# Performance work log

Hardware: AMD Instinct MI355X
Metric: run time of the kernel (lower is better)

## Reference

```python
import jax, jax.numpy as jnp
from jax import lax

D_MODEL = 2048
BATCH = 8
SEQ = 2048
DEPTH = 2

GRID_W = 64
CTX_LEN = 256
N_EVEN = (DEPTH + 1) // 2
N_ODD = DEPTH // 2
EPS = 1e-6
N_MOD = 6
D_FF = 4 * D_MODEL

HEAD_DIM = 128
NA_HEADS = 8
NA_WIDTH = NA_HEADS * HEAD_DIM
NA_KR = 8
NA_KC = 16
LRU_WIDTH = D_MODEL - NA_WIDTH
LRU_BLOCKS = 8
LRU_BLOCK = LRU_WIDTH // LRU_BLOCKS
LRU_C = 8.0
CONV_W = 4
CONV_PAD_LO = 2
AB_IN = 3 * NA_WIDTH + 2 * LRU_WIDTH
MIX_WIDTH = NA_WIDTH + LRU_WIDTH

MLA_HEADS = 16
Q_LORA = 512
KV_LORA = 512
NOPE_DIM = 128
ROPE_DIM = 64
V_DIM = 128
ROPE_BASE = 10000.0
Q_BLOCK = 128
NEG_INF = -1e30


def rms_norm(x, gain):
    x32 = x.astype(jnp.float32)
    y = x32 * lax.rsqrt(jnp.mean(jnp.square(x32), axis=-1, keepdims=True) + EPS)
    return (y * gain.astype(jnp.float32)).astype(x.dtype)


def modulate(h, shift, scale):
    return h * (1.0 + scale) + shift


def split_heads(t, n_heads):
    b, n, _ = t.shape
    return t.reshape(b, n, n_heads, -1).transpose(0, 2, 1, 3)


def merge_heads(t):
    b, h, n, d = t.shape
    return t.transpose(0, 2, 1, 3).reshape(b, n, h * d)


def softmax_attend(q, k, v, scale):
    s = jnp.einsum("bhqd,bhkd->bhqk", q, k).astype(jnp.float32) * scale
    p = jax.nn.softmax(s, axis=-1).astype(v.dtype)
    return jnp.einsum("bhqk,bhkd->bhqd", p, v)


def blocked_attend(q, k, v, scale):
    b, h, n, d = q.shape
    nb = n // Q_BLOCK
    qb = q.reshape(b, h, nb, Q_BLOCK, d).transpose(2, 0, 1, 3, 4)
    ob = lax.map(lambda qi: softmax_attend(qi, k, v, scale), qb)
    return ob.transpose(1, 2, 0, 3, 4).reshape(b, h, n, -1)


def squared_relu_mlp(h, w1, w2):
    return jnp.square(jax.nn.relu(h @ w1)) @ w2


def rope_tables(n):
    pos = jnp.arange(n)
    row = (pos // GRID_W).astype(jnp.float32)
    col = (pos % GRID_W).astype(jnp.float32)
    axis_dim = ROPE_DIM // 2
    inv = jnp.power(ROPE_BASE, -jnp.arange(0, axis_dim, 2, dtype=jnp.float32) / axis_dim)
    ang = jnp.stack([row[:, None] * inv, col[:, None] * inv], axis=1)
    return jnp.cos(ang), jnp.sin(ang)


def apply_rope(t, cos, sin):
    t32 = t.astype(jnp.float32).reshape(t.shape[:-1] + (2, 2, ROPE_DIM // 4))
    x1, x2 = t32[..., 0, :], t32[..., 1, :]
    out = jnp.stack([x1 * cos - x2 * sin, x1 * sin + x2 * cos], axis=-2)
    return out.reshape(t.shape).astype(t.dtype)


def neighbourhood_attention(q, k, v, q_c, k_c, v_c, rpb):
    b, h, s, d = q.shape
    rows = s // GRID_W
    kr = min(NA_KR, rows)
    scale = d ** -0.5
    r = jnp.arange(rows)
    row_start = jnp.clip(r - kr // 2, 0, rows - kr)
    row_idx = row_start[:, None] + jnp.arange(kr)[None, :]
    col = jnp.arange(GRID_W)
    col_start = jnp.clip(col - NA_KC // 2, 0, GRID_W - NA_KC)
    col_ok = (col[None, :] >= col_start[:, None]) & (col[None, :] < col_start[:, None] + NA_KC)
    dr = row_idx - r[:, None] + (NA_KR - 1)
    dc = jnp.clip(col[None, :] - col[:, None], -(NA_KC - 1), NA_KC - 1) + (NA_KC - 1)
    bias = rpb[:, dr[:, None, :, None], dc[None, :, None, :]]

    qg = q.reshape(b, h, rows, GRID_W, d)
    kg = k.reshape(b, h, rows, GRID_W, d)
    vg = v.reshape(b, h, rows, GRID_W, d)
    k_win = jnp.take(kg, row_idx, axis=2)
    v_win = jnp.take(vg, row_idx, axis=2)
    s_win = (jnp.einsum("bhrqd,bhrkcd->bhrqkc", qg, k_win).astype(jnp.float32) * scale
             + bias[None].astype(jnp.float32))
    s_win = jnp.where(col_ok[:, None, :], s_win, NEG_INF)
    s_ctx = jnp.einsum("bhrqd,bhnd->bhrqn", qg, k_c).astype(jnp.float32) * scale
    n_win = kr * GRID_W
    s_all = jnp.concatenate([s_win.reshape(b, h, rows, GRID_W, n_win), s_ctx], axis=-1)
    p = jax.nn.softmax(s_all, axis=-1).astype(v.dtype)
    p_win = p[..., :n_win].reshape(b, h, rows, GRID_W, kr, GRID_W)
    p_ctx = p[..., n_win:]
    o = (jnp.einsum("bhrqkc,bhrkcd->bhrqd", p_win, v_win)
         + jnp.einsum("bhrqn,bhnd->bhrqd", p_ctx, v_c))
    o_lat = o.reshape(b, h, s, d)
    o_ctx = None if q_c is None else softmax_attend(q_c, k_c, v_c, scale)
    return o_lat, o_ctx


def depthwise_conv(x, w, bias):
    n = x.shape[1]
    xp = jnp.pad(x, ((0, 0), (CONV_PAD_LO, CONV_W - 1 - CONV_PAD_LO), (0, 0)))
    y = bias
    for tap in range(CONV_W):
        y = y + xp[:, tap:tap + n] * w[tap]
    return y


def rglru_coeffs(xc, wa, ba, wx, bx, lam):
    b, n, _ = xc.shape
    xb = xc.reshape(b, n, LRU_BLOCKS, LRU_BLOCK)
    gate_r = jax.nn.sigmoid(jnp.einsum("btni,nij->btnj", xb, wa).reshape(b, n, -1) + ba)
    gate_i = jax.nn.sigmoid(jnp.einsum("btni,nij->btnj", xb, wx).reshape(b, n, -1) + bx)
    log_a = -LRU_C * gate_r.astype(jnp.float32) * jax.nn.softplus(-lam.astype(jnp.float32))
    a = jnp.exp(log_a)
    u = jnp.sqrt(-jnp.expm1(2.0 * log_a)) * (gate_i * xc).astype(jnp.float32)
    return a, u


def linear_scan(a, u, reverse):
    def combine(left, right):
        a_l, u_l = left
        a_r, u_r = right
        return a_l * a_r, a_r * u_l + u_r
    _, hs = lax.associative_scan(combine, (a, u), reverse=reverse, axis=1)
    return hs


def bidirectional_rglru(u_lat, u_ctx, conv_w, conv_b, wa, ba, wx, bx, lam, want_ctx):
    xc_l = depthwise_conv(u_lat, conv_w, conv_b)
    xc_c = depthwise_conv(u_ctx, conv_w, conv_b)
    outs_l, outs_c = [], []
    for d, rev in ((0, False), (1, True)):
        a_c, v_c = rglru_coeffs(xc_c, wa[d], ba[d], wx[d], bx[d], lam[d])
        h_c = linear_scan(a_c, v_c, rev)
        end = 0 if rev else -1
        h0 = h_c[:, end]
        a_l, v_l = rglru_coeffs(xc_l, wa[d], ba[d], wx[d], bx[d], lam[d])
        start = -1 if rev else 0
        v_l = v_l.at[:, start].add(a_l[:, start] * h0)
        outs_l.append(linear_scan(a_l, v_l, rev))
        outs_c.append(h_c)
    y_lat = (outs_l[0] + outs_l[1]).astype(u_lat.dtype)
    y_ctx = (outs_c[0] + outs_c[1]).astype(u_ctx.dtype) if want_ctx else None
    return y_lat, y_ctx


def na_rglru_mixer(h_lat, h_ctx, w_in, w_out, rpb, conv_w, conv_b, wa, ba, wx, bx, lam, want_ctx):
    cuts = [NA_WIDTH, 2 * NA_WIDTH, 3 * NA_WIDTH, 3 * NA_WIDTH + LRU_WIDTH]
    q_l, k_l, v_l, u_l, g_l = jnp.split(h_lat @ w_in, cuts, axis=-1)
    w_q, w_k, w_v, w_u, w_g = jnp.split(w_in, cuts, axis=1)
    k_c, v_c, u_c = h_ctx @ w_k, h_ctx @ w_v, h_ctx @ w_u
    q_c = split_heads(h_ctx @ w_q, NA_HEADS) if want_ctx else None
    na_l, na_c = neighbourhood_attention(
        split_heads(q_l, NA_HEADS), split_heads(k_l, NA_HEADS), split_heads(v_l, NA_HEADS),
        q_c, split_heads(k_c, NA_HEADS), split_heads(v_c, NA_HEADS), rpb)
    r_l, r_c = bidirectional_rglru(u_l, u_c, conv_w, conv_b, wa, ba, wx, bx, lam, want_ctx)
    y_lat = jnp.concatenate([merge_heads(na_l), r_l * jax.nn.gelu(g_l)], axis=-1) @ w_out
    y_ctx = None
    if want_ctx:
        y_ctx = jnp.concatenate([merge_heads(na_c), r_c * jax.nn.gelu(h_ctx @ w_g)], axis=-1) @ w_out
    return y_lat, y_ctx


def mla_queries(h, w_dq, q_norm, w_uq, rope):
    q = split_heads(rms_norm(h @ w_dq, q_norm) @ w_uq, MLA_HEADS)
    if rope is not None:
        q = jnp.concatenate([q[..., :NOPE_DIM], apply_rope(q[..., NOPE_DIM:], *rope)], axis=-1)
    return q


def mla_keys_values(h, w_dkv, kv_norm, w_ukv, rope):
    p = h @ w_dkv
    c_kv, k_pe = p[..., :KV_LORA], p[..., KV_LORA:]
    kv = split_heads(rms_norm(c_kv, kv_norm) @ w_ukv, MLA_HEADS)
    k_nope, v = kv[..., :NOPE_DIM], kv[..., NOPE_DIM:]
    k_pe = k_pe[:, None]
    if rope is not None:
        k_pe = apply_rope(k_pe, *rope)
    k = jnp.concatenate([k_nope, jnp.broadcast_to(k_pe, k_nope.shape[:-1] + (ROPE_DIM,))], axis=-1)
    return k, v


def mla_mixer(h_lat, h_ctx, w_dq, w_dkv, q_norm, w_uq, kv_norm, w_ukv, w_o, want_ctx):
    scale = (NOPE_DIM + ROPE_DIM) ** -0.5
    rope = rope_tables(h_lat.shape[1])
    q_l = mla_queries(h_lat, w_dq, q_norm, w_uq, rope)
    k_l, v_l = mla_keys_values(h_lat, w_dkv, kv_norm, w_ukv, rope)
    k_c, v_c = mla_keys_values(h_ctx, w_dkv, kv_norm, w_ukv, None)
    k_all = jnp.concatenate([k_l, k_c], axis=2)
    v_all = jnp.concatenate([v_l, v_c], axis=2)
    y_lat = merge_heads(blocked_attend(q_l, k_all, v_all, scale)) @ w_o
    y_ctx = None
    if want_ctx:
        q_c = mla_queries(h_ctx, w_dq, q_norm, w_uq, None)
        y_ctx = merge_heads(softmax_attend(q_c, k_c, v_c, scale)) @ w_o
    return y_lat, y_ctx


def _dense(key, shape, fan_in, gain=1.0):
    return gain * jax.random.normal(key, shape, jnp.float32) * fan_in ** -0.5


def _normal(key, shape, std=1.0):
    return std * jax.random.normal(key, shape, jnp.float32)


def setup_inputs(seed: int = 0) -> dict:
    key = jax.random.key(seed)
    ks = jax.random.split(key, 28)
    D = D_MODEL
    a_base = jax.random.uniform(ks[19], (N_EVEN, 2, LRU_WIDTH), jnp.float32, 0.9, 0.999) ** (1.0 / LRU_C)
    return {
        "x": _normal(ks[0], (BATCH, SEQ, D)),
        "c": _normal(ks[1], (BATCH, D)),
        "ctx": _normal(ks[2], (BATCH, CTX_LEN, D)),
        "c_ctx": _normal(ks[3], (D,)),
        "mod_w": _dense(ks[4], (DEPTH, D, N_MOD * D), D, 0.5),
        "mod_b": _normal(ks[5], (DEPTH, N_MOD * D), 0.02),
        "norm_mix": 1.0 + _normal(ks[6], (DEPTH, D), 0.02),
        "norm_mlp": 1.0 + _normal(ks[7], (DEPTH, D), 0.02),
        "mlp_w1": _dense(ks[8], (DEPTH, D, D_FF), D),
        "mlp_w2": _dense(ks[9], (DEPTH, D_FF, D), D_FF),
        "ab_w_in": _dense(ks[10], (N_EVEN, D, AB_IN), D),
        "ab_w_out": _dense(ks[11], (N_EVEN, MIX_WIDTH, D), MIX_WIDTH),
        "na_rpb": _normal(ks[12], (N_EVEN, NA_HEADS, 2 * NA_KR - 1, 2 * NA_KC - 1), 0.1),
        "lru_conv_w": _dense(ks[13], (N_EVEN, CONV_W, LRU_WIDTH), CONV_W),
        "lru_conv_b": _normal(ks[14], (N_EVEN, LRU_WIDTH), 0.02),
        "lru_wa": _dense(ks[15], (N_EVEN, 2, LRU_BLOCKS, LRU_BLOCK, LRU_BLOCK), LRU_BLOCK),
        "lru_ba": _normal(ks[16], (N_EVEN, 2, LRU_WIDTH), 0.02),
        "lru_wx": _dense(ks[17], (N_EVEN, 2, LRU_BLOCKS, LRU_BLOCK, LRU_BLOCK), LRU_BLOCK),
        "lru_bx": _normal(ks[18], (N_EVEN, 2, LRU_WIDTH), 0.02),
# ... rest of the reference not shown
```

## Files before the change

### kernel.hip

```cpp
#include <hip/hip_runtime.h>
#include <hip/hip_cooperative_groups.h>
#include <cstdio>
#include <cmath>
#include <cstdint>
namespace cg = cooperative_groups;

#define LAS __attribute__((address_space(3)))
typedef unsigned short bf16_t;
typedef short bf16x8 __attribute__((ext_vector_type(8)));
typedef short s16x4 __attribute__((ext_vector_type(4)));
typedef float f32x4 __attribute__((ext_vector_type(4)));
typedef float f32x2 __attribute__((ext_vector_type(2)));
typedef float f32x16 __attribute__((ext_vector_type(16)));
typedef unsigned u32x4 __attribute__((ext_vector_type(4)));
typedef unsigned u32x2 __attribute__((ext_vector_type(2)));

constexpr int DM = 2048, NBATCH = 8, SEQ = 2048, CTXL = 256, ML = NBATCH * SEQ, MC = NBATCH * CTXL, MT = ML + MC;
constexpr int DFF = 8192, ABIN = 5120, NMOD6 = 6 * DM;
constexpr int LDS_BYTES = 155648;

constexpr size_t OFF_WIN  = 0;
constexpr size_t OFF_WOUT = OFF_WIN  + (size_t)5120 * 2048 * 2;
constexpr size_t OFF_W1   = OFF_WOUT + (size_t)2048 * 2048 * 2;
constexpr size_t OFF_W2   = OFF_W1   + (size_t)2 * 8192 * 2048 * 2;
// ... 366 lines not shown
#define MASK(P0, P1, t) do { if constexpr (MODE == 0) { if ((t) >= J.nA) { const int _w = (t) - J.nA; const int _kr = J.lo + _w; \
      if (_w < J.nwin && _kr >= rs && _kr < rs + 8) { const float* _tr = tab + (_kr - rq + 7) * 31 + 15 - qc; \
        _Pragma("unroll") for (int r = 0; r < 16; ++r) { const int kc0 = crow(r, hi); \
          const float b0 = _tr[kc0], b1 = _tr[kc0 + 32]; \
          P0[r] = ((unsigned)(kc0 - cs_) < 16u) ? P0[r] + b0 : -1e30f; P1[r] = ((unsigned)(kc0 + 32 - cs_) < 16u) ? P1[r] + b1 : -1e30f; } } \
      else { _Pragma("unroll") for (int r = 0; r < 16; ++r) { P0[r] = -1e30f; P1[r] = -1e30f; } } } } } while (0)
  f32x16 pA0, pA1, pB0, pB1; float mnA, mnB, alA, alB; bf16x8 pa0, pa1, pa2, pa3; const int NT = J.NT;
  SLOAD(0); SWAIT(); SWRITE(0); __syncthreads();
  qkt<DQK>(pA0, pA1, K_lds, qr, ql, r32, hi); MASK(pA0, pA1, 0); partialSM(pA0, pA1, m_reg, mnA, alA, C, THRS);
  SLOAD(1);
  SWAIT(); SWRITE(1); __syncthreads();
  for (int j = 1; j + 1 < NT; j += 2) {
    SBAR(); qkt<DQK>(pB0, pB1, K_lds + SHM_K, qr, ql, r32, hi);
    finishSM(pA0, pA1, alA, l_reg, pa0, pa1, pa2, pa3); SBAR();
    SLOAD(j + 1); SBAR();
    pv_d0(o, vb0, pa0, pa1, pa2, pa3); MASK(pB0, pB1, j); partialSM(pB0, pB1, m_reg, mnB, alB, C, THRS);
    __syncthreads(); SWAIT(); SWRITE(0);
    RESC(alB); __syncthreads();
    SBAR(); qkt<DQK>(pA0, pA1, K_lds, qr, ql, r32, hi);
    finishSM(pB0, pB1, alB, l_reg, pa0, pa1, pa2, pa3); SBAR();
    SLOAD(j + 2); SBAR();
    pv_d0(o, vb0 + (int)SHM_V, pa0, pa1, pa2, pa3); MASK(pA0, pA1, j + 1); partialSM(pA0, pA1, m_reg, mnA, alA, C, THRS);
    __syncthreads(); SWAIT(); SWRITE(1);
    RESC(alA); __syncthreads();
  }
  SBAR(); qkt<DQK>(pB0, pB1, K_lds + SHM_K, qr, ql, r32, hi);
  finishSM(pA0, pA1, alA, l_reg, pa0, pa1, pa2, pa3); SBAR();
  pv_d0(o, vb0, pa0, pa1, pa2, pa3); MASK(pB0, pB1, NT - 1); partialSM(pB0, pB1, m_reg, mnB, alB, C, THRS);
  __syncthreads(); RESC(alB);
  finishSM(pB0, pB1, alB, l_reg, pa0, pa1, pa2, pa3); SBAR();
  pv_d0(o, vb0 + (int)SHM_V, pa0, pa1, pa2, pa3);
  if (hi == 0) li_l[r32] = l_reg; asm volatile("s_waitcnt lgkmcnt(0)" ::: "memory");
  float rli[16];
#pragma unroll
  for (int r = 0; r < 16; ++r) rli[r] = __builtin_amdgcn_rcpf(li_l[crow(r, hi)]);
  bf16_t* Ow = J.Ob + (size_t)(wid * QBLK) * J.ldo;
#pragma unroll
  for (int r = 0; r < 16; ++r) { const int orow = crow(r, hi);
#pragma unroll
    for (int d0 = 0; d0 < 4; ++d0) Ow[(size_t)orow * J.ldo + d0 * 32 + r32] = (bf16_t)(cvt_pk_bf16(o[d0][r] * rli[r], 0.f) & 0xffffu); }
#undef TROW
#undef SLOAD
#undef SWRITE
#undef SWAIT
#undef RESC
#undef MASK
}
}

__constant__ int XJOB[11][6] = {
  {10, 0, 2048, 5120, 0, 0},
  {11, 0, 2048, 2048, 0, 640},
  {8, 0, 2048, 8192, 0, 896},
  {9, 0, 8192, 2048, 0, 1920},
  {20, 0, 2048, 512, 0, 2944},
  {21, 0, 2048, 576, 512, 3008},
  {8, 2048 * 8, 2048, 8192, 0, 3088},
  {9, 8192 * 2, 8192, 2048, 0, 4112},
  {23, 0, 512, 3072, 0, 5136},
  {25, 0, 512, 4096, 0, 5232},
  {26, 0, 2048, 2048, 0, 5360},
};
constexpr int N_XT = 5616, N_EARLY = 3088, N_GEMV = 192;

__device__ __forceinline__ size_t xjob_dst(int j) {
  switch (j) {
    case 0: return OFF_WIN; case 1: return OFF_WOUT; case 2: return OFF_W1; case 3: return OFF_W2;
    case 4: return OFF_WD; case 5: return OFF_WD; case 6: return OFF_W1 + (size_t)8192 * 2048 * 2; case 7: return OFF_W2 + (size_t)2048 * 8192 * 2;
    case 8: return OFF_WUQ; case 9: return OFF_WUKV; default: return OFF_WO;
  }
}

__device__ __forceinline__ void xpose_tile(const Params& p, int tt, float* fs, int tid) {
  int j = 0;
#pragma unroll
  for (int q = 1; q < 11; ++q) if (tt >= XJOB[q][5]) j = q;
  const int K = XJOB[j][2], N = XJOB[j][3], tl = tt - XJOB[j][5];
  const int tilesN = (N + 127) / 128; const int tk = tl / tilesN, tn = tl % tilesN;
  const float* src = p.in[XJOB[j][0]] + (size_t)XJOB[j][1] * 1024;
  bf16_t* dst = (bf16_t*)(p.ws + xjob_dst(j)) + (size_t)XJOB[j][4] * K;
  const int k0 = tk * 128, n0 = tn * 128;
  { const int nn = (tid & 31) * 4, kr = tid >> 5; f32x4 v[8];
#pragma unroll
    for (int q = 0; q < 8; ++q) v[q] = (n0 + nn < N) ? *(const f32x4*)(src + (size_t)(k0 + kr + 16 * q) * N + n0 + nn) : (f32x4){0.f, 0.f, 0.f, 0.f};
#pragma unroll
    for (int q = 0; q < 8; ++q) { float* d = fs + (kr + 16 * q) * 129 + nn; d[0] = v[q][0]; d[1] = v[q][1]; d[2] = v[q][2]; d[3] = v[q][3]; } }
  __syncthreads();
  { const int nl = tid >> 4, kc = (tid & 15) * 8;
#pragma unroll
    for (int q = 0; q < 4; ++q) { const int n = nl + 32 * q;
      if (n0 + n < N) { float e[8];
#pragma unroll
        for (int i = 0; i < 8; ++i) e[i] = fs[(kc + i) * 129 + n];
        u32x4 w; w.x = cvt_pk_bf16(e[0], e[1]); w.y = cvt_pk_bf16(e[2], e[3]); w.z = cvt_pk_bf16(e[4], e[5]); w.w = cvt_pk_bf16(e[6], e[7]);
        *(u32x4*)(dst + (size_t)(n0 + n) * K + k0 + kc) = w; } } }
}
__device__ __forceinline__ void xpose_deferred(const Params& p, char* shm, int lo, int hi, int c0) {
  if ((int)blockIdx.x < c0) return;
  const int tid = otid();
  for (int t = lo + (int)blockIdx.x - c0; t < hi; t += (int)gridDim.x - c0) { __syncthreads(); xpose_tile(p, N_EARLY + t, (float*)shm, tid); }
}

__device__ __forceinline__ void phase0(const Params& p, char* shm) {
  const int tid = otid();
  float* fs = (float*)shm;
  bool cond_ready = false;
  const int n_xt0 = (gridDim.x == 256) ? N_EARLY : N_XT;
  const int T0_TOTAL = N_GEMV + n_xt0 + 8 + 1 + 1;
  for (int task = blockIdx.x; task < T0_TOTAL; task += gridDim.x) {
    __syncthreads();
    if (task < N_GEMV) {
      float* condS = fs;
      float* red = fs + 9 * 2048;
      if (!cond_ready) {
        for (int i = tid; i < 9 * 2048; i += 512) { const int r = i >> 11, k = i & 2047; const float v = r < 8 ? p.in[1][r * 2048 + k] : p.in[3][k]; condS[i] = v / (1.f + __expf(-v)); }
        cond_ready = true;
        __syncthreads();
      }
      const int l = task / 96, col0 = (task % 96) * 128;
      const int cp = (tid & 63) * 2, ks = tid >> 6;
      const float* W = p.in[4] + ((size_t)l * 2048 + ks * 256) * NMOD6 + col0 + cp;
      float a0[9], a1[9];
#pragma unroll
      for (int r = 0; r < 9; ++r) { a0[r] = 0.f; a1[r] = 0.f; }
      for (int k = 0; k < 256; k += 8) {
        f32x2 w[8];
#pragma unroll
        for (int u = 0; u < 8; ++u) w[u] = *(const f32x2*)(W + (size_t)(k + u) * NMOD6);
#pragma unroll
        for (int u = 0; u < 8; ++u) {
#pragma unroll
          for (int r = 0; r < 9; ++r) { const float cv = condS[r * 2048 + ks * 256 + k + u]; a0[r] = fmaf(cv, w[u].x, a0[r]); a1[r] = fmaf(cv, w[u].y, a1[r]); }
        }
      }
#pragma unroll
      for (int r = 0; r < 9; ++r) { red[(ks * 9 + r) * 128 + cp] = a0[r]; red[(ks * 9 + r) * 128 + cp + 1] = a1[r]; }
      __syncthreads();
      float* modv = (float*)(p.ws + OFF_MODV);
      for (int i = tid; i < 9 * 128; i += 512) { const int r = i >> 7, c = i & 127; float s = 0.f;
#pragma unroll
        for (int q = 0; q < 8; ++q) s += red[(q * 9 + r) * 128 + c];
        modv[((size_t)l * 9 + r) * NMOD6 + col0 + c] = s + p.in[5][(size_t)l * NMOD6 + col0 + c]; }
    } else if (task < N_GEMV + n_xt0) {
      xpose_tile(p, task - N_GEMV, fs, tid);
    } else if (task < N_GEMV + n_xt0 + 8) {
      const int blk = task - (N_GEMV + n_xt0);
      bf16_t* WL = (bf16_t*)(p.ws + OFF_WL) + (size_t)blk * 512 * 128;
      for (int i = tid; i < 512 * 128; i += 512) { const int n = i >> 7, k = i & 127; const int d = n >> 8, g = (n >> 7) & 1, jj = n & 127;
        const float v = (g ? p.in[17] : p.in[15])[(((size_t)d * 8 + blk) * 128 + k) * 128 + jj];
        WL[i] = (bf16_t)(cvt_pk_bf16(v, 0.f) & 0xffffu); }
    } else if (task == N_GEMV + n_xt0 + 8) {
      u32x4* z = (u32x4*)(p.ws + OFF_WD + (size_t)1088 * 2048 * 2);
      for (int i = tid; i < 192 * 2048 * 2 / 16; i += 512) z[i] = (u32x4){0u, 0u, 0u, 0u};
    } else {
      float* rt = (float*)(p.ws + OFF_ROPE);
      for (int i = tid; i < 1024; i += 512) { const int pos = i >> 4, f = i & 15; const float ang = (float)pos * p.inv[f]; rt[2 * i] = cosf(ang); rt[2 * i + 1] = sinf(ang); }
    }
  }
}

template <int MODE, bool FIX, bool LAT_F32, bool CTX_F32>
__device__ __forceinline__ void norm_rows(const void* src_lat, const void* src_ctx, int nrows, const float* gain, const float* shift, const float* scale, void* dst,
                                          bf16_t* xfix = nullptr, const float* part = nullptr) {
  const int tid_ = otid(); const int lane = tid_ & 63, wv = tid_ >> 6;
  f32x4 g[4][2];
#pragma unroll
  for (int i = 0; i < 4; ++i) { g[i][0] = *(const f32x4*)(gain + i * 512 + lane * 8); g[i][1] = *(const f32x4*)(gain + i * 512 + lane * 8 + 4); }
  for (int row = blockIdx.x * 8 + wv; row < nrows; row += gridDim.x * 8) {
    f32x4 v[4][2];
    const bool islat = row < ML;
    const bool f32src = islat ? LAT_F32 : CTX_F32;
    const void* sp = islat ? src_lat : src_ctx;
    if (f32src) { const float* s = (const float*)sp + (size_t)row * DM + lane * 8;
#pragma unroll
      for (int i = 0; i < 4; ++i) { v[i][0] = *(const f32x4*)(s + i * 512); v[i][1] = *(const f32x4*)(s + i * 512 + 4); } }
    else { const bf16_t* s = (const bf16_t*)sp + (size_t)row * DM + lane * 8;
#pragma unroll
      for (int i = 0; i < 4; ++i) { const u32x4 w = *(const u32x4*)(s + i * 512);
        v[i][0] = (f32x4){bflo(w.x), bfhi(w.x), bflo(w.y), bfhi(w.y)}; v[i][1] = (f32x4){bflo(w.z), bfhi(w.z), bflo(w.w), bfhi(w.w)}; } }
    if constexpr (FIX) { if (!islat) {
      const float* pp = part + (size_t)(row - ML) * DM + lane * 8;
#pragma unroll
      for (int q = 0; q < 4; ++q)
#pragma unroll
        for (int i = 0; i < 4; ++i) { v[i][0] += *(const f32x4*)(pp + (size_t)q * MC * DM + i * 512); v[i][1] += *(const f32x4*)(pp + (size_t)q * MC * DM + i * 512 + 4); }
// ... 50 lines not shown
      const u32x4 qw = *(const u32x4*)(s + lane * 8);
      float q[8] = {bflo(qw.x), bfhi(qw.x), bflo(qw.y), bfhi(qw.y), bflo(qw.z), bfhi(qw.z), bflo(qw.w), bfhi(qw.w)};
      float ssq = 0.f;
#pragma unroll
      for (int i = 0; i < 8; ++i) ssq += q[i] * q[i];
      ssq = wave_sum(ssq);
      const float rstd = rsqrtf(ssq * (1.f / 512.f) + 1e-6f); u32x4 w;
      w.x = cvt_pk_bf16(q[0] * rstd * gq[0], q[1] * rstd * gq[1]); w.y = cvt_pk_bf16(q[2] * rstd * gq[2], q[3] * rstd * gq[3]);
      w.z = cvt_pk_bf16(q[4] * rstd * gq[4], q[5] * rstd * gq[5]); w.w = cvt_pk_bf16(q[6] * rstd * gq[6], q[7] * rstd * gq[7]);
      *(u32x4*)(QN + (size_t)row * 512 + lane * 8) = w;
    }
    {
      const int l8 = lane & 7;
      const u32x4 kw = *(const u32x4*)(s + 1024 + l8 * 8);
      float k[8] = {bflo(kw.x), bfhi(kw.x), bflo(kw.y), bfhi(kw.y), bflo(kw.z), bfhi(kw.z), bflo(kw.w), bfhi(kw.w)};
      float o[8];
      if (row < ML) {
        const int tok = row & 2047; const int ax = l8 >> 2, half = (l8 >> 1) & 1; const int pos = ax == 0 ? (tok >> 6) : (tok & 63);
        const float* cs = rope + (size_t)(pos * 16 + (l8 & 1) * 8) * 2;
#pragma unroll
        for (int i = 0; i < 8; ++i) { const float other = __shfl_xor(k[i], 2, 64); const float co = cs[2 * i], si = cs[2 * i + 1];
          o[i] = half == 0 ? (k[i] * co - other * si) : (other * si + k[i] * co); }
      } else {
#pragma unroll
        for (int i = 0; i < 8; ++i) o[i] = k[i];
      }
      if (lane < 8) { u32x4 w; w.x = cvt_pk_bf16(o[0], o[1]); w.y = cvt_pk_bf16(o[2], o[3]); w.z = cvt_pk_bf16(o[4], o[5]); w.w = cvt_pk_bf16(o[6], o[7]);
        *(u32x4*)(KPE + (size_t)row * 64 + lane * 8) = w; }
    }
  }
}

constexpr int XCP = 136;
template <int REV, int EMIT>
__device__ __forceinline__ void lru_dir(const LAS bf16_t* XC, LAS float* HF, const bf16x8 (&Wr)[4], const bf16x8 (&Wi)[4], float ba, float bx, float sp8,
                                        float& carry, float& Atot, int tid, int wv, int fr, int fq, const LAS bf16_t* GE, bf16_t* Op,
                                        unsigned* SDp, const unsigned (&sd)[8][4]) {
  const int lane = fq * 16 + fr;
#pragma unroll
  for (int mm = 0; mm < 8; ++mm) {
    const int m = REV ? 7 - mm : mm;
    float av[4], uv[4];
    if constexpr (EMIT == 0) {
      f32x4 gr = {0.f, 0.f, 0.f, 0.f}, gi = {0.f, 0.f, 0.f, 0.f};
#pragma unroll
      for (int ks = 0; ks < 4; ++ks) {
        const bf16x8 a = *(const LAS bf16x8*)(XC + (16 * m + fr) * XCP + ks * 32 + fq * 8);
        gr = __builtin_amdgcn_mfma_f32_16x16x32_bf16(a, Wr[ks], gr, 0, 0, 0);
        gi = __builtin_amdgcn_mfma_f32_16x16x32_bf16(a, Wi[ks], gi, 0, 0, 0);
      }
#pragma unroll
      for (int j = 0; j < 4; ++j) {
        const float xc = bf2f(XC[(16 * m + 4 * fq + j) * XCP + 16 * wv + fr]);
        const float r = __builtin_amdgcn_rcpf(1.f + __builtin_amdgcn_exp2f(fmaf(gr[j], -1.4426950408889634f, ba)));
        const float ig = __builtin_amdgcn_rcpf(1.f + __builtin_amdgcn_exp2f(fmaf(gi[j], -1.4426950408889634f, bx)));
        const float la = -sp8 * r;
        const float a = __builtin_amdgcn_exp2f(la);
        av[j] = a;
        uv[j] = __builtin_amdgcn_sqrtf(fmaf(-a, a, 1.f)) * (ig * xc);
        SDp[(size_t)(16 * m + 4 * fq + j) * 1024] = cvt_pk_bf16(la, uv[j]);
      }
    } else {
#pragma unroll
      for (int j = 0; j < 4; ++j) { av[j] = __builtin_amdgcn_exp2f(bflo(sd[m][j])); uv[j] = bfhi(sd[m][j]); }
    }
    float s[4], P[4];
    if (!REV) { s[0] = uv[0]; P[0] = av[0];
#pragma unroll
      for (int j = 1; j < 4; ++j) { s[j] = fmaf(av[j], s[j - 1], uv[j]); P[j] = av[j] * P[j - 1]; } }
    else { s[3] = uv[3]; P[3] = av[3];
#pragma unroll
      for (int j = 2; j >= 0; --j) { s[j] = fmaf(av[j], s[j + 1], uv[j]); P[j] = av[j] * P[j + 1]; } }
    float A = REV ? P[0] : P[3], U = REV ? s[0] : s[3];
    { const int src = REV ? lane + 16 : lane - 16; const float Ap = __shfl(A, src & 63, 64), Up = __shfl(U, src & 63, 64);
      const bool on = REV ? (fq <= 2) : (fq >= 1); if (on) { U = fmaf(A, Up, U); A = A * Ap; } }
    { const int src = REV ? lane + 32 : lane - 32; const float Ap = __shfl(A, src & 63, 64), Up = __shfl(U, src & 63, 64);
      const bool on = REV ? (fq <= 1) : (fq >= 2); if (on) { U = fmaf(A, Up, U); A = A * Ap; } }
    float Ae, Ue;
    { const int src = REV ? lane + 16 : lane - 16; Ae = __shfl(A, src & 63, 64); Ue = __shfl(U, src & 63, 64);
      const bool first = REV ? (fq == 3) : (fq == 0); if (first) { Ae = 1.f; Ue = 0.f; } }
    const float cr = fmaf(Ae, carry, Ue);
    if (EMIT == 1) {
#pragma unroll
      for (int j = 0; j < 4; ++j) HF[(m * 4 + j) * 512 + tid] = fmaf(P[j], cr, s[j]);
    }
    if (EMIT == 2) {
#pragma unroll
      for (int j = 0; j < 4; ++j) { const float hsum = HF[(m * 4 + j) * 512 + tid] + fmaf(P[j], cr, s[j]);
        const int tl = 16 * m + 4 * fq + j;
        const float ge = bf2f(GE[tl * XCP + 16 * wv + fr]);
        Op[(size_t)tl * DM] = (bf16_t)(cvt_pk_bf16(hsum * ge, 0.f) & 0xffffu); }
    }
    const int lastl = REV ? fr : 48 + fr;
    const float At = __shfl(A, lastl, 64), Ut = __shfl(U, lastl, 64);
    carry = fmaf(At, carry, Ut); Atot *= At;
  }
}

template <int PASS>
__device__ __forceinline__ void lru_task(const Params& p, int task, char* shm) {
  const int tid = otid(), lane = tid & 63, wv = tid >> 6, fr = lane & 15, fq = lane >> 4;
  const int ci = task % 18, blk = (task / 18) & 7, b = task / 144;
  const bf16_t* P = (const bf16_t*)(p.ws + OFF_P);
  LAS bf16_t* XC = (LAS bf16_t*)shm;
  LAS float* HF = (LAS float*)(shm + 128 * XCP * 2);
  LAS bf16_t* GE = (LAS bf16_t*)(shm + 128 * XCP * 2 + 32 * 512 * 4);
  const int L = ci < 2 ? 256 : 2048, tl0 = ci < 2 ? ci * 128 : (ci - 2) * 128;
  const size_t rowbase = ci < 2 ? (size_t)ML + b * 256 : (size_t)b * 2048;
  const int ch = blk * 128 + 16 * wv + fr;
  unsigned* SD0 = (unsigned*)(p.ws + OFF_X) + (rowbase + tl0) * 1024 + ch;
  unsigned* SD1 = SD0 + (size_t)MT * 1024;
  float* LS = (float*)(p.ws + OFF_LSUM) + (size_t)((b * 8 + blk) * 18) * 2 * 128 * 2;
  bf16_t* Op = (bf16_t*)(p.ws + OFF_MIX) + (rowbase + tl0) * DM + 1024 + ch;
  __syncthreads();
  if constexpr (PASS == 1) {
    {
      const int cg = tid & 15; const int ch0 = blk * 128 + cg * 8;
      float cw[4][8], cb[8];
#pragma unroll
      for (int e = 0; e < 8; ++e) { cb[e] = p.in[14][ch0 + e];
#pragma unroll
        for (int tp = 0; tp < 4; ++tp) cw[tp][e] = p.in[13][tp * 1024 + ch0 + e]; }
      u32x4 wld[4][4];
#pragma unroll
      for (int it = 0; it < 4; ++it)
#pragma unroll
        for (int tp = 0; tp < 4; ++tp) { const int tl = tl0 + (tid >> 4) + 32 * it + tp - 2; const int tlc = min(max(tl, 0), L - 1);
          wld[it][tp] = *(const u32x4*)(P + (rowbase + tlc) * ABIN + 3072 + ch0); }
#pragma unroll
      for (int it = 0; it < 4; ++it) { const int t = (tid >> 4) + 32 * it; float acc[8];
#pragma unroll
        for (int e = 0; e < 8; ++e) acc[e] = cb[e];
#pragma unroll
        for (int tp = 0; tp < 4; ++tp) { const int tl = tl0 + t + tp - 2; const bool ok = (tl >= 0 && tl < L);
          const u32x4 w = wld[it][tp];
          const float x[8] = {bflo(w.x), bfhi(w.x), bflo(w.y), bfhi(w.y), bflo(w.z), bfhi(w.z), bflo(w.w), bfhi(w.w)};
#pragma unroll
          for (int e = 0; e < 8; ++e) acc[e] = fmaf(cw[tp][e], ok ? x[e] : 0.f, acc[e]); }
        u32x4 o; o.x = cvt_pk_bf16(acc[0], acc[1]); o.y = cvt_pk_bf16(acc[2], acc[3]); o.z = cvt_pk_bf16(acc[4], acc[5]); o.w = cvt_pk_bf16(acc[6], acc[7]);
        *(LAS u32x4*)(XC + t * XCP + cg * 8) = o; }
    }
    __syncthreads();
    const bf16_t* WL = (const bf16_t*)(p.ws + OFF_WL) + (size_t)blk * 512 * 128;
    const unsigned nosd[8][4] = {};
#pragma unroll
    for (int d = 0; d < 2; ++d) {
      bf16x8 Wr[4], Wi[4];
#pragma unroll
      for (int ks = 0; ks < 4; ++ks) { Wr[ks] = *(const bf16x8*)(WL + (size_t)(256 * d + 16 * wv + fr) * 128 + ks * 32 + fq * 8); Wi[ks] = *(const bf16x8*)(WL + (size_t)(256 * d + 128 + 16 * wv + fr) * 128 + ks * 32 + fq * 8); }
      const float ba = -1.4426950408889634f * p.in[16][1024 * d + ch], bx = -1.4426950408889634f * p.in[18][1024 * d + ch]; const float lam = p.in[19][1024 * d + ch];
      const float sp8 = 1.4426950408889634f * 8.f * (fmaxf(-lam, 0.f) + log1pf(__expf(-fabsf(lam))));
      float carry = 0.f, Atot = 1.f;
      if (d == 0) lru_dir<0, 0>(XC, HF, Wr, Wi, ba, bx, sp8, carry, Atot, tid, wv, fr, fq, GE, Op, SD0, nosd);
      else        lru_dir<1, 0>(XC, HF, Wr, Wi, ba, bx, sp8, carry, Atot, tid, wv, fr, fq, GE, Op, SD1, nosd);
      if (fq == 0) *(f32x2*)(LS + ((size_t)(ci * 2 + d) * 128 + 16 * wv + fr) * 2) = (f32x2){Atot, carry};
    }
  } else {
    unsigned sdf[8][4], sdr[8][4];
#pragma unroll
    for (int m = 0; m < 8; ++m)
#pragma unroll
      for (int j = 0; j < 4; ++j) { sdf[m][j] = SD0[(size_t)(16 * m + 4 * fq + j) * 1024]; sdr[m][j] = SD1[(size_t)(16 * m + 4 * fq + j) * 1024]; }
    {
      const int cg = tid & 15; const int ch0 = blk * 128 + cg * 8;
      u32x4 gl[4];
#pragma unroll
      for (int it = 0; it < 4; ++it) gl[it] = *(const u32x4*)(P + (rowbase + tl0 + (tid >> 4) + 32 * it) * ABIN + 4096 + ch0);
#pragma unroll
      for (int it = 0; it < 4; ++it) { const u32x4 w = gl[it];
        float x[8] = {bflo(w.x), bfhi(w.x), bflo(w.y), bfhi(w.y), bflo(w.z), bfhi(w.z), bflo(w.w), bfhi(w.w)};
#pragma unroll
        for (int e = 0; e < 8; ++e) { const float g = x[e]; const float z = 0.7978845608028654f * (g + 0.044715f * g * g * g); x[e] = g * __builtin_amdgcn_rcpf(1.f + __builtin_amdgcn_exp2f(-2.8853900817779268f * z)); }
        u32x4 o; o.x = cvt_pk_bf16(x[0], x[1]); o.y = cvt_pk_bf16(x[2], x[3]); o.z = cvt_pk_bf16(x[4], x[5]); o.w = cvt_pk_bf16(x[6], x[7]);
        *(LAS u32x4*)(GE + ((tid >> 4) + 32 * it) * XCP + cg * 8) = o; }
    }
    float carryF = 0.f, carryR = 0.f;
    { f32x2 su[17];
#pragma unroll
      for (int c2 = 0; c2 < 17; ++c2) su[c2] = (c2 < ci) ? *(const f32x2*)(LS + ((size_t)(c2 * 2 + 0) * 128 + 16 * wv + fr) * 2) : (f32x2){1.f, 0.f};
#pragma unroll
      for (int c2 = 0; c2 < 17; ++c2) carryF = fmaf(su[c2].x, carryF, su[c2].y); }
    { const int pos = ci < 2 ? (1 - ci) : (19 - ci);
      f32x2 su[17];
#pragma unroll
      for (int q = 0; q < 17; ++q) { const int c2 = q < 2 ? 1 - q : 19 - q; su[q] = (q < pos) ? *(const f32x2*)(LS + ((size_t)(c2 * 2 + 1) * 128 + 16 * wv + fr) * 2) : (f32x2){1.f, 0.f}; }
#pragma unroll
      for (int q = 0; q < 17; ++q) carryR = fmaf(su[q].x, carryR, su[q].y); }
    __syncthreads();
    const bf16x8 nw[4] = {};
    float At0 = 1.f, At1 = 1.f;
    lru_dir<0, 1>(XC, HF, nw, nw, 0.f, 0.f, 0.f, carryF, At0, tid, wv, fr, fq, GE, Op, SD0, sdf);
    lru_dir<1, 2>(XC, HF, nw, nw, 0.f, 0.f, 0.f, carryR, At1, tid, wv, fr, fq, GE, Op, SD1, sdr);
  }
}

__device__ __forceinline__ void na_task(const Params& p, int task, char* shm) {
  const int qb = task & 7, h = (task >> 3) & 7, b = task >> 6;
  const bf16_t* P = (const bf16_t*)(p.ws + OFF_P); bf16_t* MIX = (bf16_t*)(p.ws + OFF_MIX);
  __syncthreads();
  { float* tb = (float*)(shm + 2 * att::SHM_V + 2 * (64 * 128 * 2) + att::NW * 256) + 64;
    for (int i = otid(); i < 15 * 31; i += 512) tb[i] = p.in[12][h * 465 + i] * 11.313708498984761f; }
  att::Job J;
  J.Qb = P + (size_t)(b * 2048 + qb * 256) * ABIN + h * 128; J.ldq = ABIN;
  J.Kb = P + 1024 + h * 128; J.Vb = P + 2048 + h * 128; J.ldk = ABIN; J.Pe = nullptr;
  J.Ob = MIX + (size_t)(b * 2048 + qb * 256) * DM + h * 128; J.ldo = DM;
  const int r0 = qb * 4; const int lo = min(max(r0 - 4, 0), 24), hiw = min(max(r0 - 1, 0), 24) + 7;
  J.lo = lo; J.nwin = hiw - lo + 1; J.qb4 = r0;
  J.nA = 4; J.rowA = ML + b * 256; J.rowB = b * 2048 + lo * 64;
  J.NT = (4 + J.nwin + 1) & ~1;
  J.rope = nullptr; J.tok0 = 0;
  __syncthreads();
  att::attn_body<0>(J, shm);
}
__device__ __forceinline__ void ctxattn_task(const Params& p, int task, char* shm) {
  const int h = task & 7, b = task >> 3;
  const bf16_t* P = (const bf16_t*)(p.ws + OFF_P); bf16_t* MIX = (bf16_t*)(p.ws + OFF_MIX);
  __syncthreads();
  att::Job J;
  J.Qb = P + (size_t)(ML + b * 256) * ABIN + h * 128; J.ldq = ABIN;
  J.Kb = P + 1024 + h * 128; J.Vb = P + 2048 + h * 128; J.ldk = ABIN; J.Pe = nullptr;
  J.Ob = MIX + (size_t)(ML + b * 256) * DM + h * 128; J.ldo = DM;
  J.NT = 4; J.nA = 4; J.rowA = ML + b * 256; J.rowB = 0; J.qb4 = 0; J.lo = 0; J.nwin = 0; J.rope = nullptr; J.tok0 = 0;
  att::attn_body<1>(J, shm);
}
__device__ __forceinline__ void mla_task(const Params& p, int task, char* shm) {
// ... 54 lines not shown
    if (old + 1u == (gen + 1u) * nloc) {
      __builtin_amdgcn_fence(__ATOMIC_RELEASE, "agent");
      asm volatile("s_waitcnt vmcnt(0)" ::: "memory");
      const unsigned og = xb_add(&bar[XB_TOP], 1u);
      const unsigned tg = og / nx;
      if (og + 1u == (tg + 1u) * nx) xb_add(&bar[XB_TOPGEN], 1u);
      else XB_SPIN(xb_ld(&bar[XB_TOPGEN]) == tg, bar);
      __builtin_amdgcn_fence(__ATOMIC_ACQUIRE, "agent");
      xb_add(&bar[XB_XGEN(b.x)], 1u);
      asm volatile("s_waitcnt vmcnt(0)" ::: "memory");
    } else {
      XB_SPIN(xb_ld(&bar[XB_XGEN(b.x)]) == gen, bar);
      __builtin_amdgcn_fence(__ATOMIC_ACQUIRE, "agent");
      asm volatile("s_waitcnt vmcnt(0)" ::: "memory");
    }
  }
  __syncthreads();
}

template <class Epi>
__device__ __forceinline__ void run_gemm(char* shm, const bf16_t* A, int lda, const bf16_t* Bt, int ldb, int K, int nM, int nN, const Epi& E) {
  pg8::Gemm g; g.A = A; g.Bt = Bt; g.lda = lda; g.ldb = ldb; g.K = K; g.nM = nM; g.nN = nN;
  pg8::StaticOrder S; S.init(nM, nN, gridDim.x, blockIdx.x);
  __syncthreads();
  pg8::gemm_phase<Epi, pg8::StaticOrder>((LAS unsigned char*)shm, g, S, E);
}
template <class Epi>
__device__ __forceinline__ void run_gemm_split(char* shm, const bf16_t* A, int lda, const bf16_t* Bt, int ldb, int K, int pm0, int nMs, int nN, int NS, const Epi& E) {
  pg8::Gemm g; g.A = A; g.Bt = Bt; g.lda = lda; g.ldb = ldb; g.K = K / NS; g.nM = nMs; g.nN = nN;
  pg8::SplitOrder S; S.init(pm0, nMs, nN, NS, K / NS, gridDim.x, blockIdx.x);
  __syncthreads();
  pg8::gemm_phase<Epi, pg8::SplitOrder>((LAS unsigned char*)shm, g, S, E);
}

#ifndef NO_MEGA
__global__ void __launch_bounds__(512, 2) fwd_megakernel(Params p) {
  extern __shared__ __attribute__((aligned(16))) char shm[];
  cg::grid_group grid = cg::this_grid();
  char* ws = p.ws;
  const float* modv = (const float*)(ws + OFF_MODV);
  bf16_t* X = (bf16_t*)(ws + OFF_X);
  bf16_t* H = (bf16_t*)(ws + OFF_H);

  volatile LAS unsigned* xst = (volatile LAS unsigned*)((LAS char*)shm + (LDS_BYTES - 16));
  if (threadIdx.x == 0) { xst[0] = 0u; xst[1] = 0u; }
  __syncthreads();
  const XcdBarrier xbar = xcd_barrier_post((unsigned*)(ws + OFF_BAR), xst);
  phase0(p, shm);
  grid.sync();
  norm_rows<0, false, true, true>(p.in[0], p.in[2] - (size_t)ML * DM, MT, p.in[6], modv + 0 * DM, modv + 1 * DM, H);
  xcd_barrier(xbar);
  { pg8::EpiBf16<0> E; E.O = (bf16_t*)(ws + OFF_P); E.ldc = ABIN;
    run_gemm(shm, H, DM, (const bf16_t*)(ws + OFF_WIN), DM, DM, MT / 256, ABIN / 256, E); }
  if (gridDim.x == 256) xpose_deferred(p, shm, 0, 2112, 160);
  xcd_barrier(xbar);
  for (int t = blockIdx.x; t < 512 + 64 + 1152; t += gridDim.x) {
    if (t < 512) na_task(p, t, shm);
    else if (t < 576) ctxattn_task(p, t - 512, shm);
    else lru_task<1>(p, t - 576, shm);
  }
  xcd_barrier(xbar);
  for (int t = blockIdx.x; t < 1152; t += gridDim.x) lru_task<2>(p, t, shm);
  xcd_barrier(xbar);
  { pg8::EpiResid<true> E; E.xin = p.in[0]; E.xout = X; E.gate = modv + 2 * DM;
    run_gemm(shm, (const bf16_t*)(ws + OFF_MIX), DM, (const bf16_t*)(ws + OFF_WOUT), DM, DM, ML / 256, DM / 256, E); }
  { pg8::EpiPartial E; E.part = (float*)(ws + OFF_PART); E.gate = modv + 2 * DM; E.kp2 = (DM / 4) * 2;
    run_gemm_split(shm, (const bf16_t*)(ws + OFF_MIX), DM, (const bf16_t*)(ws + OFF_WOUT), DM, DM, ML / 256, MC / 256, DM / 256, 4, E); }
  xcd_barrier(xbar);
  norm_rows<0, true, false, true>(X, p.in[2] - (size_t)ML * DM, MT, p.in[7], modv + 3 * DM, modv + 4 * DM, H, X, (const float*)(ws + OFF_PART));
  xcd_barrier(xbar);
  { pg8::EpiBf16<1> E; E.O = (bf16_t*)(ws + OFF_HID); E.ldc = DFF;
    run_gemm(shm, H, DM, (const bf16_t*)(ws + OFF_W1), DM, DM, MT / 256, DFF / 256, E); }
  xcd_barrier(xbar);
  { pg8::EpiResid<false> E; E.xin = X; E.xout = X; E.gate = modv + 5 * DM;
    run_gemm(shm, (const bf16_t*)(ws + OFF_HID), DFF, (const bf16_t*)(ws + OFF_W2), DFF, DFF, ML / 256, DM / 256, E); }
  { pg8::EpiPartial E; E.part = (float*)(ws + OFF_PART); E.gate = modv + 5 * DM; E.kp2 = (DFF / 4) * 2;
    run_gemm_split(shm, (const bf16_t*)(ws + OFF_HID), DFF, (const bf16_t*)(ws + OFF_W2), DFF, DFF, ML / 256, MC / 256, DM / 256, 4, E); }
  xcd_barrier(xbar);
  const float* modv1 = modv + (size_t)9 * NMOD6;
  norm_rows<0, true, false, false>(X, X, MT, p.in[6] + DM, modv1 + 0 * DM, modv1 + 1 * DM, H, X, (const float*)(ws + OFF_PART));
  xcd_barrier(xbar);
  { pg8::EpiBf16<0> E; E.O = (bf16_t*)(ws + OFF_QA); E.ldc = 1280;
    run_gemm(shm, H, DM, (const bf16_t*)(ws + OFF_WD), DM, DM, MT / 256, 1280 / 256, E); }
  if (gridDim.x == 256) xpose_deferred(p, shm, 2112, N_XT - N_EARLY, 104);
  xcd_barrier(xbar);
  mla_norm_rows(p);
  xcd_barrier(xbar);
  { pg8::EpiBf16<0> E; E.O = (bf16_t*)(ws + OFF_Q); E.ldc = 3072;
    run_gemm(shm, (const bf16_t*)(ws + OFF_QN), 512, (const bf16_t*)(ws + OFF_WUQ), 512, 512, ML / 256, 3072 / 256, E); }
  { pg8::EpiBf16<0> E; E.O = (bf16_t*)(ws + OFF_KV); E.ldc = 4096;
    run_gemm(shm, (const bf16_t*)(ws + OFF_CKVN), 512, (const bf16_t*)(ws + OFF_WUKV), 512, 512, MT / 256, 4096 / 256, E); }
  xcd_barrier(xbar);
  for (int t = blockIdx.x; t < 1024; t += gridDim.x) mla_task(p, t, shm);
  xcd_barrier(xbar);
  { pg8::EpiResid<false> E; E.xin = X; E.xout = X; E.gate = modv1 + 2 * DM;
    run_gemm(shm, H, DM, (const bf16_t*)(ws + OFF_WO), DM, DM, ML / 256, DM / 256, E); }
  xcd_barrier(xbar);
  norm_rows<0, false, false, false>(X, X, ML, p.in[7] + DM, modv1 + 3 * DM, modv1 + 4 * DM, H);
  xcd_barrier(xbar);
  { pg8::EpiBf16<1> E; E.O = (bf16_t*)(ws + OFF_HID); E.ldc = DFF;
    run_gemm(shm, H, DM, (const bf16_t*)(ws + OFF_W1 + (size_t)8192 * 2048 * 2), DM, DM, ML / 256, DFF / 256, E); }
  xcd_barrier(xbar);
  { pg8::EpiResid<false> E; E.xin = X; E.xout = X; E.gate = modv1 + 5 * DM;
    run_gemm(shm, (const bf16_t*)(ws + OFF_HID), DFF, (const bf16_t*)(ws + OFF_W2 + (size_t)2048 * 8192 * 2), DFF, DFF, ML / 256, DM / 256, E); }
  xcd_barrier(xbar);
  norm_rows<1, false, false, false>(X, X, ML, p.in[27], nullptr, nullptr, p.out);
}

extern "C" void kernel_launch(void* const* d_in, const int* in_sizes, int n_in, void* d_out, int out_size, void* d_ws, size_t ws_size, hipStream_t stream) {
  static int grid_blocks = 0;
  if (!grid_blocks) {
    if (n_in != 28 || ws_size < WS_NEED || out_size != ML * DM) { fprintf(stderr, "kernel_launch: unexpected shapes (n_in %d, ws %zu need %zu, out %d)\n", n_in, ws_size, (size_t)WS_NEED, out_size); return; }
    if (hipFuncSetAttribute((const void*)fwd_megakernel, hipFuncAttributeMaxDynamicSharedMemorySize, LDS_BYTES) != hipSuccess) { fprintf(stderr, "kernel_launch: LDS attribute failed\n"); return; }
    int dev = 0, cus = 0, per_cu = 0;
    hipGetDevice(&dev);
    hipDeviceGetAttribute(&cus, hipDeviceAttributeMultiprocessorCount, dev);
    hipOccupancyMaxActiveBlocksPerMultiprocessor(&per_cu, fwd_megakernel, 512, LDS_BYTES);
    if (per_cu < 1) { fprintf(stderr, "kernel_launch: occupancy query gave %d\n", per_cu); return; }
    grid_blocks = cus;
  }
  Params p{};
  for (int i = 0; i < 28; ++i) p.in[i] = (const float*)d_in[i];
  p.out = (float*)d_out; p.ws = (char*)d_ws;
  for (int i = 0; i < 16; ++i) p.inv[i] = (float)pow(10000.0, -(double)i / 16.0);
  hipMemsetAsync((char*)d_ws + OFF_BAR, 0, 16384, stream);
  void* args[] = {&p};
  hipError_t e = hipLaunchCooperativeKernel((void*)fwd_megakernel, dim3(grid_blocks), dim3(512), args, LDS_BYTES, stream);
  if (e != hipSuccess) fprintf(stderr, "cooperative launch failed: %s (grid %d)\n", hipGetErrorString(e), grid_blocks);
}
#endif
```

Before: 4.073 ms.

## Rebalance weight-transpose scheduling across phases and vectorize conditioning GEMV

Reorders the transpose job table so the MLA down-projection weights come before W2. Phase 0 now transposes only W_in, while the other jobs are spread across the slack after the first GEMM and across the NA/LRU task loop. Phase 0 gets an explicit per-block assignment: 192 blocks do the GEMV, and the remaining blocks each take ten transpose tiles. The modulation GEMV now loads weights in batches of 32 and reads cond with vector LDS loads. The LRU gate math is rewritten from exp2 with prescaled constants to __expf, with a clamp added inside the sqrt. That part reads as a cleanup or safety fix, and it may add instructions.

```diff
diff --git a/kernel.hip b/kernel.hip
--- a/kernel.hip
+++ b/kernel.hip
@@ -442,21 +442,21 @@
   {10, 0, 2048, 5120, 0, 0},
   {11, 0, 2048, 2048, 0, 640},
   {8, 0, 2048, 8192, 0, 896},
-  {9, 0, 8192, 2048, 0, 1920},
-  {20, 0, 2048, 512, 0, 2944},
-  {21, 0, 2048, 576, 512, 3008},
+  {20, 0, 2048, 512, 0, 1920},
+  {21, 0, 2048, 576, 512, 1984},
+  {9, 0, 8192, 2048, 0, 2064},
   {8, 2048 * 8, 2048, 8192, 0, 3088},
   {9, 8192 * 2, 8192, 2048, 0, 4112},
   {23, 0, 512, 3072, 0, 5136},
   {25, 0, 512, 4096, 0, 5232},
   {26, 0, 2048, 2048, 0, 5360},
 };
-constexpr int N_XT = 5616, N_EARLY = 3088, N_GEMV = 192;
+constexpr int N_XT = 5616, N_EARLY = 640, N_SLOTA_END = 2752, N_SLOTB_END = 3088, N_GEMV = 192;
 
 __device__ __forceinline__ size_t xjob_dst(int j) {
   switch (j) {
-    case 0: return OFF_WIN; case 1: return OFF_WOUT; case 2: return OFF_W1; case 3: return OFF_W2;
-    case 4: return OFF_WD; case 5: return OFF_WD; case 6: return OFF_W1 + (size_t)8192 * 2048 * 2; case 7: return OFF_W2 + (size_t)2048 * 8192 * 2;
+    case 0: return OFF_WIN; case 1: return OFF_WOUT; case 2: return OFF_W1; case 3: return OFF_WD; case 4: return OFF_WD;
+    case 5: return OFF_W2; case 6: return OFF_W1 + (size_t)8192 * 2048 * 2; case 7: return OFF_W2 + (size_t)2048 * 8192 * 2;
     case 8: return OFF_WUQ; case 9: return OFF_WUKV; default: return OFF_WO;
   }
 }
@@ -488,7 +488,7 @@
 __device__ __forceinline__ void xpose_deferred(const Params& p, char* shm, int lo, int hi, int c0) {
   if ((int)blockIdx.x < c0) return;
   const int tid = otid();
-  for (int t = lo + (int)blockIdx.x - c0; t < hi; t += (int)gridDim.x - c0) { __syncthreads(); xpose_tile(p, N_EARLY + t, (float*)shm, tid); }
+  for (int t = lo + (int)blockIdx.x - c0; t < hi; t += (int)gridDim.x - c0) { __syncthreads(); xpose_tile(p, t, (float*)shm, tid); }
 }
 
 __device__ __forceinline__ void phase0(const Params& p, char* shm) {
@@ -497,7 +497,13 @@
   bool cond_ready = false;
   const int n_xt0 = (gridDim.x == 256) ? N_EARLY : N_XT;
   const int T0_TOTAL = N_GEMV + n_xt0 + 8 + 1 + 1;
-  for (int task = blockIdx.x; task < T0_TOTAL; task += gridDim.x) {
+  for (int it = 0; ; ++it) {
+    int task;
+    if (gridDim.x == 256) {
+      const int c = blockIdx.x;
+      if (c < 192) { if (it == 0) task = c; else if (it == 1 && c < 10) task = N_GEMV + n_xt0 + c; else break; }
+      else { if (it < 10) task = N_GEMV + (c - 192) * 10 + it; else break; }
+    } else { task = blockIdx.x + it * gridDim.x; if (task >= T0_TOTAL) break; }
     __syncthreads();
     if (task < N_GEMV) {
       float* condS = fs;
@@ -513,14 +519,17 @@
       float a0[9], a1[9];
 #pragma unroll
       for (int r = 0; r < 9; ++r) { a0[r] = 0.f; a1[r] = 0.f; }
-      for (int k = 0; k < 256; k += 8) {
-        f32x2 w[8];
-#pragma unroll
-        for (int u = 0; u < 8; ++u) w[u] = *(const f32x2*)(W + (size_t)(k + u) * NMOD6);
-#pragma unroll
-        for (int u = 0; u < 8; ++u) {
-#pragma unroll
-          for (int r = 0; r < 9; ++r) { const float cv = condS[r * 2048 + ks * 256 + k + u]; a0[r] = fmaf(cv, w[u].x, a0[r]); a1[r] = fmaf(cv, w[u].y, a1[r]); }
+      const LAS float* condL = (const LAS float*)(LAS char*)shm;
+      for (int k = 0; k < 256; k += 32) {
+        f32x2 w[32];
+#pragma unroll
+        for (int u = 0; u < 32; ++u) w[u] = *(const f32x2*)(W + (size_t)(k + u) * NMOD6);
+#pragma unroll
+        for (int u4 = 0; u4 < 8; ++u4) {
+#pragma unroll
+          for (int r = 0; r < 9; ++r) { const f32x4 cv = *(const LAS f32x4*)(condL + r * 2048 + ks * 256 + k + 4 * u4);
+#pragma unroll
+            for (int e = 0; e < 4; ++e) { a0[r] = fmaf(cv[e], w[4 * u4 + e].x, a0[r]); a1[r] = fmaf(cv[e], w[4 * u4 + e].y, a1[r]); } }
         }
       }
 #pragma unroll
@@ -677,17 +686,16 @@
 #pragma unroll
       for (int j = 0; j < 4; ++j) {
         const float xc = bf2f(XC[(16 * m + 4 * fq + j) * XCP + 16 * wv + fr]);
-        const float r = __builtin_amdgcn_rcpf(1.f + __builtin_amdgcn_exp2f(fmaf(gr[j], -1.4426950408889634f, ba)));
-        const float ig = __builtin_amdgcn_rcpf(1.f + __builtin_amdgcn_exp2f(fmaf(gi[j], -1.4426950408889634f, bx)));
+        const float r = __builtin_amdgcn_rcpf(1.f + __expf(-(gr[j] + ba))), ig = __builtin_amdgcn_rcpf(1.f + __expf(-(gi[j] + bx)));
         const float la = -sp8 * r;
-        const float a = __builtin_amdgcn_exp2f(la);
+        const float a = __expf(la);
         av[j] = a;
-        uv[j] = __builtin_amdgcn_sqrtf(fmaf(-a, a, 1.f)) * (ig * xc);
+        uv[j] = __builtin_amdgcn_sqrtf(fmaxf(fmaf(-a, a, 1.f), 0.f)) * (ig * xc);
         SDp[(size_t)(16 * m + 4 * fq + j) * 1024] = cvt_pk_bf16(la, uv[j]);
       }
     } else {
 #pragma unroll
-      for (int j = 0; j < 4; ++j) { av[j] = __builtin_amdgcn_exp2f(bflo(sd[m][j])); uv[j] = bfhi(sd[m][j]); }
+      for (int j = 0; j < 4; ++j) { av[j] = __expf(bflo(sd[m][j])); uv[j] = bfhi(sd[m][j]); }
     }
     float s[4], P[4];
     if (!REV) { s[0] = uv[0]; P[0] = av[0];
@@ -773,8 +781,8 @@
       bf16x8 Wr[4], Wi[4];
 #pragma unroll
       for (int ks = 0; ks < 4; ++ks) { Wr[ks] = *(const bf16x8*)(WL + (size_t)(256 * d + 16 * wv + fr) * 128 + ks * 32 + fq * 8); Wi[ks] = *(const bf16x8*)(WL + (size_t)(256 * d + 128 + 16 * wv + fr) * 128 + ks * 32 + fq * 8); }
-      const float ba = -1.4426950408889634f * p.in[16][1024 * d + ch], bx = -1.4426950408889634f * p.in[18][1024 * d + ch]; const float lam = p.in[19][1024 * d + ch];
-      const float sp8 = 1.4426950408889634f * 8.f * (fmaxf(-lam, 0.f) + log1pf(__expf(-fabsf(lam))));
+      const float ba = p.in[16][1024 * d + ch], bx = p.in[18][1024 * d + ch]; const float lam = p.in[19][1024 * d + ch];
+      const float sp8 = 8.f * (fmaxf(-lam, 0.f) + log1pf(__expf(-fabsf(lam))));
       float carry = 0.f, Atot = 1.f;
       if (d == 0) lru_dir<0, 0>(XC, HF, Wr, Wi, ba, bx, sp8, carry, Atot, tid, wv, fr, fq, GE, Op, SD0, nosd);
       else        lru_dir<1, 0>(XC, HF, Wr, Wi, ba, bx, sp8, carry, Atot, tid, wv, fr, fq, GE, Op, SD1, nosd);
@@ -795,7 +803,7 @@
       for (int it = 0; it < 4; ++it) { const u32x4 w = gl[it];
         float x[8] = {bflo(w.x), bfhi(w.x), bflo(w.y), bfhi(w.y), bflo(w.z), bfhi(w.z), bflo(w.w), bfhi(w.w)};
 #pragma unroll
-        for (int e = 0; e < 8; ++e) { const float g = x[e]; const float z = 0.7978845608028654f * (g + 0.044715f * g * g * g); x[e] = g * __builtin_amdgcn_rcpf(1.f + __builtin_amdgcn_exp2f(-2.8853900817779268f * z)); }
+        for (int e = 0; e < 8; ++e) { const float g = x[e]; const float z = 0.7978845608028654f * (g + 0.044715f * g * g * g); x[e] = g * __builtin_amdgcn_rcpf(1.f + __expf(-2.f * z)); }
         u32x4 o; o.x = cvt_pk_bf16(x[0], x[1]); o.y = cvt_pk_bf16(x[2], x[3]); o.z = cvt_pk_bf16(x[4], x[5]); o.w = cvt_pk_bf16(x[6], x[7]);
         *(LAS u32x4*)(GE + ((tid >> 4) + 32 * it) * XCP + cg * 8) = o; }
     }
@@ -956,13 +964,16 @@
   xcd_barrier(xbar);
   { pg8::EpiBf16<0> E; E.O = (bf16_t*)(ws + OFF_P); E.ldc = ABIN;
     run_gemm(shm, H, DM, (const bf16_t*)(ws + OFF_WIN), DM, DM, MT / 256, ABIN / 256, E); }
-  if (gridDim.x == 256) xpose_deferred(p, shm, 0, 2112, 160);
-  xcd_barrier(xbar);
-  for (int t = blockIdx.x; t < 512 + 64 + 1152; t += gridDim.x) {
-    if (t < 512) na_task(p, t, shm);
-    else if (t < 576) ctxattn_task(p, t - 512, shm);
-    else lru_task<1>(p, t - 576, shm);
-  }
+  if (gridDim.x == 256) xpose_deferred(p, shm, N_EARLY, N_SLOTA_END, 160);
+  xcd_barrier(xbar);
+  { const int nxb = (gridDim.x == 256) ? (N_SLOTB_END - N_SLOTA_END) : 0;
+    const int tid0 = otid();
+    for (int t = blockIdx.x; t < 512 + 64 + 1152 + nxb; t += gridDim.x) {
+      if (t < 512) na_task(p, t, shm);
+      else if (t < 576) ctxattn_task(p, t - 512, shm);
+      else if (t < 1728) lru_task<1>(p, t - 576, shm);
+      else { __syncthreads(); xpose_tile(p, N_SLOTA_END + (t - 1728), (float*)shm, tid0); }
+    } }
   xcd_barrier(xbar);
   for (int t = blockIdx.x; t < 1152; t += gridDim.x) lru_task<2>(p, t, shm);
   xcd_barrier(xbar);
@@ -986,7 +997,7 @@
   xcd_barrier(xbar);
   { pg8::EpiBf16<0> E; E.O = (bf16_t*)(ws + OFF_QA); E.ldc = 1280;
     run_gemm(shm, H, DM, (const bf16_t*)(ws + OFF_WD), DM, DM, MT / 256, 1280 / 256, E); }
-  if (gridDim.x == 256) xpose_deferred(p, shm, 2112, N_XT - N_EARLY, 104);
+  if (gridDim.x == 256) xpose_deferred(p, shm, N_SLOTB_END, N_XT, 104);
   xcd_barrier(xbar);
   mla_norm_rows(p);
   xcd_barrier(xbar);
```

Result: no change. 4.064 ms (-0.2%).
